# Kernel tuning notes

Measured on AMD Instinct MI355X. Metric: run time of the kernel, lower is better.

Reference implementation:

```python
import math
import jax, jax.numpy as jnp
from jax import lax
import numpy as np

D_MODEL = 1024
BATCH = 8
SEQ = 4096
DEPTH = 2

PLE_DIM = 256
D_FF = 2816
RMS_EPS = 1e-6
N_NORMS = 8

A_GROUPS = 4
A_WIDTH = 256
A_GROUP_DIM = A_WIDTH // A_GROUPS
A_CHUNK = 128

B_GROUPS = 4
B_WIDTH = 256
B_GROUP_DIM = B_WIDTH // B_GROUPS
CONV_W = 4
LRU_C = 8.0

C_HEADS = 8
C_KV_GROUPS = 2
C_HPG = C_HEADS // C_KV_GROUPS
HEAD_DIM = 64
C_WIDTH = C_HEADS * HEAD_DIM
KV_W = C_KV_GROUPS * HEAD_DIM
CMP_LEN = 32
CMP_STRIDE = 16
CMP_HIDDEN = 128
SEL_LEN = 64
SEL_TOP = 16
WINDOW = 512
Q_BLOCK = 64
FORCE_SCORE = 1e4
NEG = -1e30

N_BUCKETS = 32
MAX_DISTANCE = 1024

D_MIX = A_WIDTH + B_WIDTH + C_WIDTH
IN_SPLITS = (A_WIDTH, A_WIDTH, B_WIDTH, B_WIDTH, C_WIDTH, KV_W, KV_W, KV_W, KV_W, KV_W, KV_W, C_HEADS, C_HEADS, C_HEADS)
N_IN = 2 * A_WIDTH + 2 * B_WIDTH + C_WIDTH + 6 * KV_W + 3 * C_HEADS


def rmsnorm(x, g):
    xf = x.astype(jnp.float32)
    y = xf * lax.rsqrt(jnp.mean(xf * xf, axis=-1, keepdims=True) + RMS_EPS)
    return (y * g.astype(jnp.float32)).astype(x.dtype)


def swiglu(x, wg, wu, wd):
    return (jax.nn.silu(x @ wg) * (x @ wu)) @ wd


def t5_bucket(dist):
    n = jnp.maximum(dist, 0)
    max_exact = N_BUCKETS // 2
    nf = jnp.maximum(n, max_exact).astype(jnp.float32)
    large = max_exact + (jnp.log(nf / max_exact) / math.log(MAX_DISTANCE / max_exact)
                         * (N_BUCKETS - max_exact)).astype(jnp.int32)
    large = jnp.minimum(large, N_BUCKETS - 1)
    return jnp.where(n < max_exact, n, large)


def spatial_gating(u, v, norm_g, w_s, b_s):
    bn, s, _ = u.shape
    nc = s // A_CHUNK
    v = rmsnorm(v, norm_g).reshape(bn, nc, A_CHUNK, A_GROUPS, A_GROUP_DIM)
    w = jnp.where(jnp.tril(jnp.ones((A_CHUNK, A_CHUNK), bool)), w_s, 0)
    mixed = jnp.einsum('gts,bcsgd->bctgd', w, v) + b_s.T[None, None, :, :, None]
    return u * mixed.reshape(bn, s, A_WIDTH)


def rg_lru_block(xb, gate, conv_w, conv_b, wa, ba, wx, bx, lam):
    bn, s, w = xb.shape
    xp = jnp.pad(xb, ((0, 0), (CONV_W - 1, 0), (0, 0)))
    xc = sum(xp[:, k:k + s] * conv_w[k] for k in range(CONV_W)) + conv_b
    xg = xc.reshape(bn, s, B_GROUPS, B_GROUP_DIM)
    r = jax.nn.sigmoid(jnp.einsum('bsgi,gij->bsgj', xg, wa).reshape(bn, s, w) + ba)
    i = jax.nn.sigmoid(jnp.einsum('bsgi,gij->bsgj', xg, wx).reshape(bn, s, w) + bx)
    log_a = -LRU_C * r.astype(jnp.float32) * jax.nn.softplus(-lam.astype(jnp.float32))
    a = jnp.exp(log_a)
    b_in = jnp.sqrt(-jnp.expm1(2.0 * log_a)) * (i * xc).astype(jnp.float32)

    def combine(left, right):
        a1, b1 = left
        a2, b2 = right
        return a1 * a2, a2 * b1 + b2

    _, hs = lax.associative_scan(combine, (a, b_in), axis=1)
    return hs.astype(xb.dtype) * jax.nn.gelu(gate)


def compress(k, pos, w1, b1, w2, b2):
    bn, s, g, d = k.shape
    n_cmp = (s - CMP_LEN) // CMP_STRIDE + 1
    idx = jnp.arange(n_cmp)[:, None] * CMP_STRIDE + jnp.arange(CMP_LEN)[None, :]
    blk = k[:, idx] + pos[None, None, :, None, :]
    blk = jnp.moveaxis(blk, 3, 2).reshape(bn, n_cmp, g, CMP_LEN * d)
    return jax.nn.gelu(blk @ w1 + b1) @ w2 + b2


def nsa(q, kc_raw, vc_raw, ks, vs, kw, vw, gc, gs, gw, rel_bias, cmp_pos, cmp_w1, cmp_b1, cmp_w2, cmp_b2):
    bn, s = q.shape[:2]
    G, R, D = C_KV_GROUPS, C_HPG, HEAD_DIM
    n_cmp = (s - CMP_LEN) // CMP_STRIDE + 1
    n_sel = s // SEL_LEN
    top = min(SEL_TOP, n_sel)
    nq = s // Q_BLOCK
    scale = HEAD_DIM ** -0.5

    kc = compress(kc_raw, cmp_pos[0], cmp_w1[0], cmp_b1[0], cmp_w2[0], cmp_b2[0])
    vc = compress(vc_raw, cmp_pos[1], cmp_w1[1], cmp_b1[1], cmp_w2[1], cmp_b2[1])
    cs = jnp.arange(n_cmp) * CMP_STRIDE
    cmp_end = cs + CMP_LEN - 1
    ss = jnp.arange(n_sel) * SEL_LEN
    overlap = jnp.clip(jnp.minimum(cs[:, None] + CMP_LEN, ss[None] + SEL_LEN)
                       - jnp.maximum(cs[:, None], ss[None]), 0, None).astype(jnp.float32) / CMP_LEN
    ks_blk = ks.reshape(bn, n_sel, SEL_LEN, G, D).transpose(0, 3, 1, 2, 4)
    vs_blk = vs.reshape(bn, n_sel, SEL_LEN, G, D).transpose(0, 3, 1, 2, 4)
    kw_pad = jnp.pad(kw, ((0, 0), (WINDOW, 0), (0, 0), (0, 0)))
    vw_pad = jnp.pad(vw, ((0, 0), (WINDOW, 0), (0, 0), (0, 0)))
    rb_heads = rel_bias.astype(jnp.float32).reshape(N_BUCKETS, G, R)
    rb_grp = rb_heads.transpose(1, 0, 2)
    bi = jnp.arange(bn)[:, None, None, None]
    gi = jnp.arange(G)[None, None, :, None]
    gi5 = jnp.arange(G)[None, None, :, None, None]
    j_sel = jnp.arange(n_sel)

    def block_fn(args):
        c, qc = args
        t = c * Q_BLOCK + jnp.arange(Q_BLOCK)
        d_c = t[:, None] - cmp_end[None]
        ok_c = d_c >= 0
        lg = (jnp.einsum('btgrd,bngd->bgrtn', qc, kc).astype(jnp.float32) * scale
              + rb_heads[t5_bucket(d_c)].transpose(2, 3, 0, 1))
        p_c = jax.nn.softmax(jnp.where(ok_c, lg, NEG), axis=-1) * ok_c
        o_c = jnp.einsum('bgrtn,bngd->btgrd', p_c.astype(vc.dtype), vc)
        imp = jnp.einsum('bgrtn,nj->btgj', p_c, overlap)
        blk_t = (t // SEL_LEN)[None, :, None, None]
        forced = (j_sel == 0) | (j_sel == blk_t) | (j_sel == blk_t - 1)
        score = jnp.where(j_sel <= blk_t, jnp.where(forced, FORCE_SCORE, imp), -1.0)
        top_v, top_i = lax.top_k(score, top)
        kg = ks_blk[bi, gi, top_i]
        vg = vs_blk[bi, gi, top_i]
        tok = top_i[..., None] * SEL_LEN + jnp.arange(SEL_LEN)
        d_s = t[None, :, None, None, None] - tok
        ok_s = (d_s >= 0) & (top_v >= 0.0)[..., None]
        bias_s = jnp.moveaxis(rb_grp[gi5, t5_bucket(d_s)], -1, 3)
        lg = jnp.einsum('btgrd,btgkld->btgrkl', qc, kg).astype(jnp.float32) * scale + bias_s
        lg = jnp.where(ok_s[:, :, :, None], lg, NEG)
        p_s = jax.nn.softmax(lg.reshape(bn, Q_BLOCK, G, R, top * SEL_LEN), axis=-1).reshape(lg.shape)
        o_s = jnp.einsum('btgrkl,btgkld->btgrd', p_s.astype(vg.dtype), vg)
        kwc = lax.dynamic_slice_in_dim(kw_pad, c * Q_BLOCK, Q_BLOCK + WINDOW, axis=1)
        vwc = lax.dynamic_slice_in_dim(vw_pad, c * Q_BLOCK, Q_BLOCK + WINDOW, axis=1)
        spos = c * Q_BLOCK - WINDOW + jnp.arange(Q_BLOCK + WINDOW)
        d_w = t[:, None] - spos[None]
        ok_w = (d_w >= 0) & (d_w < WINDOW) & (spos[None] >= 0)
        lg = (jnp.einsum('btgrd,bsgd->bgrts', qc, kwc).astype(jnp.float32) * scale
              + rb_heads[t5_bucket(d_w)].transpose(2, 3, 0, 1))
        p_w = jax.nn.softmax(jnp.where(ok_w, lg, NEG), axis=-1)
        o_w = jnp.einsum('bgrts,bsgd->btgrd', p_w.astype(vwc.dtype), vwc)
        return o_c, o_s, o_w

    q_blocks = jnp.moveaxis(q.reshape(bn, nq, Q_BLOCK, G, R, D), 1, 0)
    o_c, o_s, o_w = lax.map(block_fn, (jnp.arange(nq), q_blocks))

    def unblock(o):
        return jnp.moveaxis(o, 0, 1).reshape(bn, s, C_HEADS, D)

    out = (jax.nn.sigmoid(gc)[..., None] * unblock(o_c)
           + jax.nn.sigmoid(gs)[..., None] * unblock(o_s)
           + jax.nn.sigmoid(gw)[..., None] * unblock(o_w))
    return out.reshape(bn, s, C_WIDTH)


def setup_inputs(seed: int = 0) -> dict:
    key = jax.random.key(seed)
    ks = jax.random.split(key, 26)
    L = DEPTH

    def nrm(k, shape, scale):
        return jax.random.normal(k, shape, jnp.float32) * scale

    lam_u = jax.random.uniform(ks[17], (L, B_WIDTH), jnp.float32, 0.9, 0.999)
    lam_s = lam_u ** (1.0 / LRU_C)
    return {
        "x": nrm(ks[0], (BATCH, SEQ, D_MODEL), 1.0),
        "p": nrm(ks[1], (L, BATCH, SEQ, PLE_DIM), 1.0),
        "rel_bias": nrm(ks[2], (N_BUCKETS, C_HEADS), 0.2),
        "norm_g": 1.0 + nrm(ks[3], (L, N_NORMS, D_MODEL), 0.05),
        "ffn_w_gate": nrm(ks[4], (L, 2, D_MODEL, D_FF), D_MODEL ** -0.5),
        "ffn_w_up": nrm(ks[5], (L, 2, D_MODEL, D_FF), D_MODEL ** -0.5),
        "ffn_w_down": nrm(ks[6], (L, 2, D_FF, D_MODEL), D_FF ** -0.5),
        "w_in": nrm(ks[7], (L, D_MODEL, N_IN), D_MODEL ** -0.5),
        "w_out": nrm(ks[8], (L, D_MIX, D_MODEL), D_MIX ** -0.5),
        "sgu_norm_g": 1.0 + nrm(ks[9], (L, A_WIDTH), 0.05),
        "sgu_w": nrm(ks[10], (L, A_GROUPS, A_CHUNK, A_CHUNK), A_CHUNK ** -0.5),
        "sgu_b": 1.0 + nrm(ks[11], (L, A_GROUPS, A_CHUNK), 0.1),
        "conv_w": nrm(ks[12], (L, CONV_W, B_WIDTH), CONV_W ** -0.5),
        "conv_b": nrm(ks[13], (L, B_WIDTH), 0.01),
        "lru_wa": nrm(ks[14], (L, B_GROUPS, B_GROUP_DIM, B_GROUP_DIM), B_GROUP_DIM ** -0.5),
        "lru_ba": nrm(ks[15], (L, B_WIDTH), 0.01),
        "lru_wx": nrm(ks[16], (L, B_GROUPS, B_GROUP_DIM, B_GROUP_DIM), B_GROUP_DIM ** -0.5),
        "lru_bx": nrm(ks[18], (L, B_WIDTH), 0.01),
        "lru_lambda": jnp.log(lam_s) - jnp.log1p(-lam_s),
        "cmp_pos": nrm(ks[19], (L, 2, CMP_LEN, HEAD_DIM), 0.02),
        "cmp_w1": nrm(ks[20], (L, 2, CMP_LEN * HEAD_DIM, CMP_HIDDEN), (CMP_LEN * HEAD_DIM) ** -0.5),
        "cmp_b1": nrm(ks[21], (L, 2, CMP_HIDDEN), 0.01),
        "cmp_w2": nrm(ks[22], (L, 2, CMP_HIDDEN, HEAD_DIM), CMP_HIDDEN ** -0.5),
        "cmp_b2": nrm(ks[23], (L, 2, HEAD_DIM), 0.01),
        "ple_w_gate": nrm(ks[24], (L, D_MODEL, D_MODEL), D_MODEL ** -0.5),
        "ple_w_proj": nrm(ks[25], (L, PLE_DIM, D_MODEL), PLE_DIM ** -0.5),
    }


def reference(x, p, rel_bias, norm_g, ffn_w_gate, ffn_w_up, ffn_w_down, w_in, w_out,
              sgu_norm_g, sgu_w, sgu_b, conv_w, conv_b, lru_wa, lru_ba, lru_wx, lru_bx, lru_lambda,
              cmp_pos, cmp_w1, cmp_b1, cmp_w2, cmp_b2, ple_w_gate, ple_w_proj):
    bn, s, _ = x.shape
    split_points = np.cumsum(IN_SPLITS)[:-1].tolist()
    h = x
    for i in range(DEPTH):
        g = norm_g[i]
        f = swiglu(rmsnorm(h, g[0]), ffn_w_gate[i, 0], ffn_w_up[i, 0], ffn_w_down[i, 0])
        h = h + 0.5 * rmsnorm(f, g[1])
# ... rest of the reference not shown
```

## Files before the change

kernel.hip:

```cpp
#include <hip/hip_runtime.h>
#include <hip/hip_cooperative_groups.h>
#include <cstdint>
#include <cstdio>
namespace cg = cooperative_groups;

#ifndef MK_FUSED
#define MK_FUSED 1
#endif

typedef unsigned short bf16_t;
typedef short bf16x8 __attribute__((ext_vector_type(8)));
typedef short bf16x4 __attribute__((ext_vector_type(4)));
typedef float f32x4 __attribute__((ext_vector_type(4)));
typedef unsigned long long u64;
typedef unsigned u32x4 __attribute__((ext_vector_type(4)));
typedef unsigned u32x2 __attribute__((ext_vector_type(2)));

constexpr int M_TOK = 32768, DM = 1024, DFF = 2816, NGU = 5632, NIN = 2328, LDZ = 2560, SEQ = 4096;
constexpr int NPHASE = 27;
constexpr int ZC_AU = 0, ZC_AV = 256, ZC_BX = 512, ZC_BG = 768, ZC_Q = 1024, ZC_KC = 1536, ZC_VC = 1664, ZC_KS = 1792, ZC_VS = 1920,
              ZC_KW = 2048, ZC_VW = 2176, ZC_GC = 2304, ZC_GS = 2312, ZC_GW = 2320;

constexpr size_t SZ_WGU = (size_t)NGU * 1024 * 2, SZ_WD = (size_t)1024 * DFF * 2, SZ_WIN = (size_t)LDZ * 1024 * 2, SZ_SQ = (size_t)1024 * 1024 * 2,
                 SZ_WPP = (size_t)1024 * 256 * 2, SZ_CW1 = (size_t)128 * 2048 * 2;
// ... 28 lines not shown
#define TIDX opaque_tid()
#define HTID (opaque_tid() & 255)
#define HBLK (opaque_tid() >> 8)
__device__ __forceinline__ float bf2f(bf16_t v) { return __uint_as_float(((unsigned)v) << 16); }
__device__ __forceinline__ bf16_t f2bf(float f) { unsigned u = __float_as_uint(f); u += 0x7fffu + ((u >> 16) & 1u); return (bf16_t)(u >> 16); }
__device__ __forceinline__ unsigned pk2(float lo, float hi) { unsigned r; asm("v_cvt_pk_bf16_f32 %0, %1, %2" : "=v"(r) : "v"(lo), "v"(hi)); return r; }
__device__ __forceinline__ float sigm(float x) { return __builtin_amdgcn_rcpf(1.f + __expf(-x)); }
__device__ __forceinline__ float gelu_t(float x) { float u = 0.7978845608028654f * (x + 0.044715f * x * x * x); return x * __builtin_amdgcn_rcpf(1.f + __expf(-2.f * u)); }
__device__ __forceinline__ float silu_f(float x) { return x * __builtin_amdgcn_rcpf(1.f + __expf(-x)); }
__device__ __forceinline__ f32x4 mfma16(bf16x8 a, bf16x8 b, f32x4 c) { return __builtin_amdgcn_mfma_f32_16x16x32_bf16(a, b, c, 0, 0, 0); }
__device__ __forceinline__ void glds16(const void* g, void* l) {
  __builtin_amdgcn_global_load_lds((const __attribute__((address_space(1))) unsigned*)g, (__attribute__((address_space(3))) unsigned*)l, 16, 0, 0);
}
__device__ __forceinline__ f32x4 zero4() { f32x4 z; asm volatile("v_mov_b32 %0, 0\n\tv_mov_b32 %1, 0\n\tv_mov_b32 %2, 0\n\tv_mov_b32 %3, 0" : "=v"(z[0]), "=v"(z[1]), "=v"(z[2]), "=v"(z[3])); return z; }
__device__ __forceinline__ float wave_sum(float v) {
#pragma unroll
  for (int o = 32; o > 0; o >>= 1) v += __shfl_xor(v, o);
  return v;
}
__device__ __forceinline__ void unpack8(const u32x4 u, float* f) {
  f[0] = __uint_as_float(u.x << 16); f[1] = __uint_as_float(u.x & 0xffff0000u);
  f[2] = __uint_as_float(u.y << 16); f[3] = __uint_as_float(u.y & 0xffff0000u);
  f[4] = __uint_as_float(u.z << 16); f[5] = __uint_as_float(u.z & 0xffff0000u);
  f[6] = __uint_as_float(u.w << 16); f[7] = __uint_as_float(u.w & 0xffff0000u);
}

__device__ __forceinline__ void tr_cvt_tile(const float* __restrict__ src, int N, int K, bf16_t* __restrict__ dst, int ldd, int rs, int ro, int tile, bool active, float* lds) {
  const int ntn = (N + 63) >> 6, tk = tile / ntn, tn = tile - tk * ntn, k0 = tk * 64, n0 = tn * 64, tid = HTID;
#pragma unroll
  for (int ps = 0; ps < 4; ++ps) {
    const int i = ps * 16 + (tid >> 4), j = (tid & 15) * 4;
    float4 v = make_float4(0.f, 0.f, 0.f, 0.f);
    if (active && n0 + j < N) v = *(const float4*)(src + (size_t)(k0 + i) * N + n0 + j);
    float* d = lds + i * 65 + j; d[0] = v.x; d[1] = v.y; d[2] = v.z; d[3] = v.w;
  }
  __syncthreads();
  const int j = tid >> 2, kq = tid & 3, n = n0 + j;
  if (active && n < N) {
    unsigned w[8];
#pragma unroll
    for (int q = 0; q < 8; ++q) w[q] = pk2(lds[(kq * 16 + 2 * q) * 65 + j], lds[(kq * 16 + 2 * q + 1) * 65 + j]);
    bf16_t* o = dst + (size_t)((n >> 4) * rs + (n & 15) + ro) * ldd + k0 + kq * 16;
    *(uint4*)o = make_uint4(w[0], w[1], w[2], w[3]);
    *(uint4*)(o + 8) = make_uint4(w[4], w[5], w[6], w[7]);
  }
  __syncthreads();
}
__device__ __forceinline__ void tr_cvt(const float* src, int N, int K, bf16_t* dst, int ldd, int rs, int ro, char* ldsc) {
  const int nt = ((N + 63) >> 6) * (K >> 6), hb = HBLK;
  float* lds = (float*)(ldsc + hb * 65536);
  for (int t0 = blockIdx.x * 2; t0 < nt; t0 += gridDim.x * 2) tr_cvt_tile(src, N, K, dst, ldd, rs, ro, t0 + hb, t0 + hb < nt, lds);
}

__device__ __forceinline__ void resnorm_phase(const float* hin, float* hout, const float* f, float scale, const float* gpost, const float* gpre, bf16_t* a) {
  const int tid = TIDX, lane = tid & 63;
  for (int row = blockIdx.x * 8 + (tid >> 6); row < M_TOK; row += gridDim.x * 8) {
    float4 hv[4];
#pragma unroll
    for (int i = 0; i < 4; ++i) hv[i] = *(const float4*)(hin + (size_t)row * 1024 + i * 256 + lane * 4);
    if (f) {
      float4 fv[4]; float ss = 0.f;
#pragma unroll
      for (int i = 0; i < 4; ++i) { fv[i] = *(const float4*)(f + (size_t)row * 1024 + i * 256 + lane * 4); ss += fv[i].x * fv[i].x + fv[i].y * fv[i].y + fv[i].z * fv[i].z + fv[i].w * fv[i].w; }
      ss = wave_sum(ss);
      const float r = rsqrtf(ss * (1.f / 1024.f) + 1e-6f) * scale;
#pragma unroll
      for (int i = 0; i < 4; ++i) { const float4 g = *(const float4*)(gpost + i * 256 + lane * 4);
        hv[i].x += fv[i].x * r * g.x; hv[i].y += fv[i].y * r * g.y; hv[i].z += fv[i].z * r * g.z; hv[i].w += fv[i].w * r * g.w; }
    }
#pragma unroll
    for (int i = 0; i < 4; ++i) *(float4*)(hout + (size_t)row * 1024 + i * 256 + lane * 4) = hv[i];
    if (a) {
      float ss = 0.f;
#pragma unroll
      for (int i = 0; i < 4; ++i) ss += hv[i].x * hv[i].x + hv[i].y * hv[i].y + hv[i].z * hv[i].z + hv[i].w * hv[i].w;
      ss = wave_sum(ss);
      const float r = rsqrtf(ss * (1.f / 1024.f) + 1e-6f);
#pragma unroll
      for (int i = 0; i < 4; ++i) { const float4 g = *(const float4*)(gpre + i * 256 + lane * 4);
        uint2 o; o.x = pk2(hv[i].x * r * g.x, hv[i].y * r * g.y); o.y = pk2(hv[i].z * r * g.z, hv[i].w * r * g.w);
        *(uint2*)(a + (size_t)row * 1024 + i * 256 + lane * 4) = o; }
    }
  }
}

__device__ __forceinline__ void prep_phase(const Params& P, char* ldsc) {
  char* ws = P.ws;
  for (int l = 0; l < 2; ++l) {
    for (int j = 0; j < 2; ++j) {
      const int lj = l * 2 + j;
      bf16_t* wgu = (bf16_t*)(ws + OFF_WGU + lj * SZ_WGU);
      tr_cvt(P.ffn_wg + (size_t)lj * 1024 * DFF, DFF, 1024, wgu, 1024, 32, 0, ldsc);
      tr_cvt(P.ffn_wu + (size_t)lj * 1024 * DFF, DFF, 1024, wgu, 1024, 32, 16, ldsc);
      tr_cvt(P.ffn_wd + (size_t)lj * DFF * 1024, 1024, DFF, (bf16_t*)(ws + OFF_WD + lj * SZ_WD), DFF, 16, 0, ldsc);
      tr_cvt(P.cmp_w1 + (size_t)lj * 2048 * 128, 128, 2048, (bf16_t*)(ws + OFF_CW1 + lj * SZ_CW1), 2048, 16, 0, ldsc);
    }
    tr_cvt(P.w_in + (size_t)l * 1024 * NIN, NIN, 1024, (bf16_t*)(ws + OFF_WIN + l * SZ_WIN), 1024, 16, 0, ldsc);
    tr_cvt(P.w_out + (size_t)l * 1024 * 1024, 1024, 1024, (bf16_t*)(ws + OFF_WOUT + l * SZ_SQ), 1024, 16, 0, ldsc);
    tr_cvt(P.ple_wg + (size_t)l * 1024 * 1024, 1024, 1024, (bf16_t*)(ws + OFF_WPG + l * SZ_SQ), 1024, 16, 0, ldsc);
    tr_cvt(P.ple_wp + (size_t)l * 256 * 1024, 1024, 256, (bf16_t*)(ws + OFF_WPP + l * SZ_WPP), 256, 16, 0, ldsc);
    for (int g = 0; g < 4; ++g) {
      tr_cvt(P.lru_wa + (size_t)(l * 4 + g) * 4096, 64, 64, (bf16_t*)(ws + OFF_WAT) + (l * 4 + g) * 4096, 64, 16, 0, ldsc);
      tr_cvt(P.lru_wx + (size_t)(l * 4 + g) * 4096, 64, 64, (bf16_t*)(ws + OFF_WXT) + (l * 4 + g) * 4096, 64, 16, 0, ldsc);
    }
  }
  const int tid = TIDX, gtid = blockIdx.x * 512 + tid, gn = gridDim.x * 512;
  for (int i = gtid; i < 2 * (LDZ - NIN) * 1024 / 8; i += gn) {
    const int l = i / ((LDZ - NIN) * 128), r = i - l * ((LDZ - NIN) * 128);
    *(uint4*)((bf16_t*)(ws + OFF_WIN + l * SZ_WIN) + (size_t)NIN * 1024 + (size_t)r * 8) = make_uint4(0, 0, 0, 0);
  }
  for (int i = gtid; i < 2 * 4 * 128 * 128; i += gn) { const int t = (i >> 7) & 127, s2 = i & 127; ((bf16_t*)(ws + OFF_SGUW))[i] = (s2 <= t) ? f2bf(P.sgu_w[i]) : (bf16_t)0; }
  for (int i = gtid; i < 2 * M_TOK * 256 / 4; i += gn) { const float4 v = ((const float4*)P.p)[i]; uint2 o; o.x = pk2(v.x, v.y); o.y = pk2(v.z, v.w); ((uint2*)(ws + OFF_PBF))[i] = o; }
  {
    float* lds = (float*)(ldsc + HBLK * 65536);
    for (int u = blockIdx.x; u < 4; u += gridDim.x) {
      const int t2 = HTID, kq = t2 >> 5, jq = t2 & 31;
      const float* w1 = P.cmp_w1 + (size_t)u * 2048 * 128; const float* pos = P.cmp_pos + (size_t)u * 2048;
      float4 sacc = make_float4(0.f, 0.f, 0.f, 0.f);
      for (int k = kq * 256; k < kq * 256 + 256; ++k) { const float pv = pos[k]; const float4 w = *(const float4*)(w1 + (size_t)k * 128 + jq * 4); sacc.x += pv * w.x; sacc.y += pv * w.y; sacc.z += pv * w.z; sacc.w += pv * w.w; }
      __syncthreads();
      lds[kq * 128 + jq * 4 + 0] = sacc.x; lds[kq * 128 + jq * 4 + 1] = sacc.y; lds[kq * 128 + jq * 4 + 2] = sacc.z; lds[kq * 128 + jq * 4 + 3] = sacc.w;
      __syncthreads();
      if (t2 < 128) { float t = P.cmp_b1[u * 128 + t2]; for (int q = 0; q < 8; ++q) t += lds[q * 128 + t2]; ((float*)(ws + OFF_CB1))[u * 128 + t2] = t; }
      __syncthreads();
    }
  }
  resnorm_phase(P.x, P.out, nullptr, 0.f, nullptr, P.norm_g, (bf16_t*)(ws + OFF_A));
}

constexpr int G8_HT = 128 * 64;
__device__ __forceinline__ int g8_lds_byte(int r, int c) { const int st = (r >> 4) * 2 + (c >> 5), rr = r & 15, cc = c & 31, ob = rr * 64 + cc * 2; return st * 1024 + (ob ^ (((ob >> 9) & 1) << 5)); }
__device__ __forceinline__ void g8_stage_rc(int b, int& R, int& C) { const int st = b / 1024, sb = b % 1024, swz = sb ^ (((sb >> 9) & 1) << 5); R = (st >> 1) * 16 + swz / 64; C = (st & 1) * 32 + (swz % 64) / 2; }

__device__ __forceinline__ void gemm_core(f32x4 (&acc)[2][2][4][2], const bf16_t* __restrict__ A, int lda, const bf16_t* __restrict__ Bt, int ldb, int K, char* ldsc) {
  bf16_t* shm = (bf16_t*)ldsc;
  const int tid = TIDX, wid = tid >> 6, lane = tid & 63, wr = wid >> 2, wc = wid & 3, fr = lane & 15, fq = lane >> 4;
  int sr0, sc0;
  g8_stage_rc(tid * 16, sr0, sc0);
  const bf16_t* gA0 = A + (size_t)sr0 * lda + sc0;
  const bf16_t* gB0 = Bt + (size_t)sr0 * ldb + sc0;
  const size_t a64 = (size_t)64 * lda, b64 = (size_t)64 * ldb;
  const int lane_off = (fr * 64 + fq * 16) ^ ((((fr * 64 + fq * 16) >> 9) & 1) << 5);
  const char* ldA = ldsc + wr * 8192 + lane_off;
  const char* ldB = ldsc + 65536 + wc * 4096 + lane_off;
#define SA(b, h) (shm + ((b) * 2 + (h)) * G8_HT)
#define SB(b, h) (shm + (4 + (b) * 2 + (h)) * G8_HT)
#define STAGE_A(P, h, kt) { const bf16_t* g_ = gA0 + (size_t)(h) * 2 * a64 + (kt) * 64; glds16(g_, (char*)(P) + tid * 16); glds16(g_ + a64, (char*)(P) + tid * 16 + 8192); }
#define STAGE_B(P, h, kt) { const bf16_t* g_ = gB0 + (size_t)(h) * 2 * b64 + (kt) * 64; glds16(g_, (char*)(P) + tid * 16); glds16(g_ + b64, (char*)(P) + tid * 16 + 8192); }
#define LDA(dst, b, h) _Pragma("unroll") for (int m = 0; m < 4; ++m) _Pragma("unroll") for (int k = 0; k < 2; ++k) \
    dst[m][k] = *reinterpret_cast<const bf16x8*>(ldA + ((b) * 2 + (h)) * 16384 + (m * 2 + k) * 1024)
#define LDB(dst, b, h) _Pragma("unroll") for (int n = 0; n < 2; ++n) _Pragma("unroll") for (int k = 0; k < 2; ++k) \
    dst[n][k] = *reinterpret_cast<const bf16x8*>(ldB + ((b) * 2 + (h)) * 16384 + (n * 2 + k) * 1024)
#define MMA(ai, bj, At_, Bt_) do { __builtin_amdgcn_s_setprio(1); \
    _Pragma("unroll") for (int m = 0; m < 4; ++m) _Pragma("unroll") for (int n = 0; n < 2; ++n) _Pragma("unroll") for (int k = 0; k < 2; ++k) \
      acc[ai][bj][m][n] = mfma16(Bt_[n][k], At_[m][k], acc[ai][bj][m][n]); \
    __builtin_amdgcn_s_setprio(0); } while (0)
#define WAIT_V(n) asm volatile("s_waitcnt vmcnt(" #n ")" ::: "memory")
#define WAIT_L(n) asm volatile("s_waitcnt lgkmcnt(" #n ")" ::: "memory")
#define BAR __builtin_amdgcn_s_barrier()
#define SCHED __builtin_amdgcn_sched_barrier(0)
  bf16x8 At[4][2], B0[2][2], B1[2][2];
  const int nt = K >> 6;
  STAGE_B(SB(0, 0), 0, 0); STAGE_A(SA(0, 0), 0, 0);
  STAGE_B(SB(0, 1), 1, 0); STAGE_A(SA(0, 1), 1, 0);
  if (wr == 1) BAR;
  WAIT_V(4); BAR;
  STAGE_B(SB(1, 0), 0, 1); STAGE_A(SA(1, 0), 0, 1); STAGE_B(SB(1, 1), 1, 1);
  WAIT_V(6); BAR;
#pragma nounroll
  for (int t = 0; t < nt - 2; t += 2) {
    LDB(B0, 0, 0); SCHED; LDA(At, 0, 0); STAGE_A(SA(1, 1), 1, t + 1);
    WAIT_L(8); BAR; WAIT_L(0); MMA(0, 0, At, B0); BAR; SCHED;
    LDB(B1, 0, 1); STAGE_B(SB(0, 0), 0, t + 2);
    BAR; WAIT_L(0); MMA(0, 1, At, B1); BAR;
    LDA(At, 0, 1); STAGE_A(SA(0, 0), 0, t + 2);
    BAR; WAIT_L(0); MMA(1, 0, At, B0); BAR; SCHED;
    STAGE_B(SB(0, 1), 1, t + 2);
    WAIT_V(6); BAR; MMA(1, 1, At, B1); BAR;
    LDB(B0, 1, 0); SCHED; LDA(At, 1, 0); STAGE_A(SA(0, 1), 1, t + 2);
    WAIT_L(8); BAR; WAIT_L(0); MMA(0, 0, At, B0); BAR; SCHED;
// ... 37 lines not shown
  }
}

#define GEMM_LANE const int tid_ = TIDX, lane_ = tid_ & 63, wid_ = tid_ >> 6, wr = wid_ >> 2, wc = wid_ & 3, fr = lane_ & 15, fq = lane_ >> 4
#define GEMM_EPI_LOOP _Pragma("unroll") for (int ai = 0; ai < 2; ++ai) _Pragma("unroll") for (int m = 0; m < 4; ++m) _Pragma("unroll") for (int bj = 0; bj < 2; ++bj)

__device__ __forceinline__ void gemm_up_phase(const bf16_t* a, const bf16_t* wgu, bf16_t* act, char* lds) {
  gemm_sched(NGU / 256, [&](int tm, int tn) {
    f32x4 acc[2][2][4][2];
    _Pragma("unroll") for (int i0 = 0; i0 < 2; ++i0) _Pragma("unroll") for (int i1 = 0; i1 < 2; ++i1) _Pragma("unroll") for (int i2 = 0; i2 < 4; ++i2) _Pragma("unroll") for (int i3 = 0; i3 < 2; ++i3) acc[i0][i1][i2][i3] = zero4();
    gemm_core(acc, a + (size_t)tm * 256 * 1024, 1024, wgu + (size_t)tn * 256 * 1024, 1024, 1024, lds);
    GEMM_LANE;
    GEMM_EPI_LOOP {
      const int row = tm * 256 + ai * 128 + wr * 64 + m * 16 + fr;
      const int col = tn * 128 + bj * 64 + wc * 16 + 4 * fq;
      const f32x4 g = acc[ai][bj][m][0], u = acc[ai][bj][m][1];
      uint2 o; o.x = pk2(silu_f(g[0]) * u[0], silu_f(g[1]) * u[1]); o.y = pk2(silu_f(g[2]) * u[2], silu_f(g[3]) * u[3]);
      *(uint2*)(act + (size_t)row * DFF + col) = o;
    }
  });
}

__device__ __forceinline__ void gemm_f32_phase(const bf16_t* A, int lda, const bf16_t* Bt, int K, float* out, char* lds) {
  gemm_sched(4, [&](int tm, int tn) {
    f32x4 acc[2][2][4][2];
    _Pragma("unroll") for (int i0 = 0; i0 < 2; ++i0) _Pragma("unroll") for (int i1 = 0; i1 < 2; ++i1) _Pragma("unroll") for (int i2 = 0; i2 < 4; ++i2) _Pragma("unroll") for (int i3 = 0; i3 < 2; ++i3) acc[i0][i1][i2][i3] = zero4();
    gemm_core(acc, A + (size_t)tm * 256 * lda, lda, Bt + (size_t)tn * 256 * K, K, K, lds);
    GEMM_LANE;
    GEMM_EPI_LOOP {
      const int row = tm * 256 + ai * 128 + wr * 64 + m * 16 + fr;
#pragma unroll
      for (int n = 0; n < 2; ++n) *(f32x4*)(out + (size_t)row * 1024 + tn * 256 + bj * 128 + wc * 32 + n * 16 + 4 * fq) = acc[ai][bj][m][n];
    }
  });
}

__device__ __forceinline__ void gemm_bf16_phase(const bf16_t* A, int lda, const bf16_t* Bt, int K, int TN, bf16_t* out, int ldo, char* lds) {
  gemm_sched(TN, [&](int tm, int tn) {
    f32x4 acc[2][2][4][2];
    _Pragma("unroll") for (int i0 = 0; i0 < 2; ++i0) _Pragma("unroll") for (int i1 = 0; i1 < 2; ++i1) _Pragma("unroll") for (int i2 = 0; i2 < 4; ++i2) _Pragma("unroll") for (int i3 = 0; i3 < 2; ++i3) acc[i0][i1][i2][i3] = zero4();
    gemm_core(acc, A + (size_t)tm * 256 * lda, lda, Bt + (size_t)tn * 256 * K, K, K, lds);
    GEMM_LANE;
    GEMM_EPI_LOOP {
      const int row = tm * 256 + ai * 128 + wr * 64 + m * 16 + fr;
#pragma unroll
      for (int n = 0; n < 2; ++n) {
        uint2 o; o.x = pk2(acc[ai][bj][m][n][0], acc[ai][bj][m][n][1]); o.y = pk2(acc[ai][bj][m][n][2], acc[ai][bj][m][n][3]);
        *(uint2*)(out + (size_t)row * ldo + tn * 256 + bj * 128 + wc * 32 + n * 16 + 4 * fq) = o;
      }
    }
  });
}

__device__ __forceinline__ void gemm_ple_phase(const bf16_t* a, const bf16_t* wpg, const bf16_t* pp, float* out, char* lds) {
  gemm_sched(4, [&](int tm, int tn) {
    f32x4 acc[2][2][4][2];
    _Pragma("unroll") for (int i0 = 0; i0 < 2; ++i0) _Pragma("unroll") for (int i1 = 0; i1 < 2; ++i1) _Pragma("unroll") for (int i2 = 0; i2 < 4; ++i2) _Pragma("unroll") for (int i3 = 0; i3 < 2; ++i3) acc[i0][i1][i2][i3] = zero4();
    gemm_core(acc, a + (size_t)tm * 256 * 1024, 1024, wpg + (size_t)tn * 256 * 1024, 1024, 1024, lds);
    GEMM_LANE;
    GEMM_EPI_LOOP {
      const int row = tm * 256 + ai * 128 + wr * 64 + m * 16 + fr;
#pragma unroll
      for (int n = 0; n < 2; ++n) {
        const int col = tn * 256 + bj * 128 + wc * 32 + n * 16 + 4 * fq;
        const u32x2 pv = *(const u32x2*)(pp + (size_t)row * 1024 + col);
        const f32x4 av = acc[ai][bj][m][n];
        f32x4 o;
        o[0] = sigm(av[0]) * __uint_as_float(pv.x << 16); o[1] = sigm(av[1]) * __uint_as_float(pv.x & 0xffff0000u);
        o[2] = sigm(av[2]) * __uint_as_float(pv.y << 16); o[3] = sigm(av[3]) * __uint_as_float(pv.y & 0xffff0000u);
        *(f32x4*)(out + (size_t)row * 1024 + col) = o;
      }
    }
  });
}

__device__ __forceinline__ void mixA_item(const Params& P, int layer, int idx, const bf16_t* z, bf16_t* y, char* lds) {
  const int g = idx & 3, bc = idx >> 2, tok0 = bc * 128;
  const int tid = HTID, lane = tid & 63, w = tid >> 6, fr = lane & 15, fq = lane >> 4;
  bf16_t* vT = (bf16_t*)lds;
  const float* ng = P.sgu_ng + layer * 256;
  {
    const int s = tid >> 1, half = tid & 1;
    const bf16_t* zr = z + (size_t)(tok0 + s) * LDZ + ZC_AV;
    float ss = 0.f;
#pragma unroll 4
    for (int i = 0; i < 16; ++i) { float v[8]; unpack8(*(const u32x4*)(zr + half * 128 + i * 8), v);
#pragma unroll
      for (int e = 0; e < 8; ++e) { const float t = gelu_t(v[e]); ss += t * t; } }
    ss += __shfl_xor(ss, 1);
    const float rs = rsqrtf(ss * (1.f / 256.f) + 1e-6f);
#pragma unroll
    for (int i = 0; i < 4; ++i) { float v[8]; unpack8(*(const u32x4*)(zr + g * 64 + half * 32 + i * 8), v);
#pragma unroll
      for (int e = 0; e < 8; ++e) { const int d = half * 32 + i * 8 + e; vT[d * 136 + s] = f2bf(gelu_t(v[e]) * rs * ng[g * 64 + d]); } }
  }
  __syncthreads();
  const bf16_t* W = (const bf16_t*)(P.ws + OFF_SGUW) + (size_t)((layer * 4 + g) * 128) * 128;
  f32x4 acc[2][4] = {};
  for (int ks = 0; ks <= w; ++ks) {
    bf16x8 wf[2], vf[4];
#pragma unroll
    for (int tm = 0; tm < 2; ++tm) wf[tm] = *(const bf16x8*)(W + (size_t)(32 * w + tm * 16 + fr) * 128 + ks * 32 + 8 * fq);
#pragma unroll
    for (int dn = 0; dn < 4; ++dn) vf[dn] = *(const bf16x8*)(vT + (dn * 16 + fr) * 136 + ks * 32 + 8 * fq);
#pragma unroll
    for (int tm = 0; tm < 2; ++tm)
#pragma unroll
      for (int dn = 0; dn < 4; ++dn) acc[tm][dn] = mfma16(vf[dn], wf[tm], acc[tm][dn]);
  }
#pragma unroll
  for (int tm = 0; tm < 2; ++tm) {
    const int t = 32 * w + tm * 16 + fr;
    const float bias = P.sgu_b[(layer * 4 + g) * 128 + t];
#pragma unroll
    for (int dn = 0; dn < 4; ++dn) {
      const int d = dn * 16 + 4 * fq;
      const uint2 uu = *(const uint2*)(z + (size_t)(tok0 + t) * LDZ + ZC_AU + g * 64 + d);
      const float u0 = gelu_t(__uint_as_float(uu.x << 16)), u1 = gelu_t(__uint_as_float(uu.x & 0xffff0000u)),
                  u2 = gelu_t(__uint_as_float(uu.y << 16)), u3 = gelu_t(__uint_as_float(uu.y & 0xffff0000u));
      uint2 o; o.x = pk2(u0 * (acc[tm][dn][0] + bias), u1 * (acc[tm][dn][1] + bias)); o.y = pk2(u2 * (acc[tm][dn][2] + bias), u3 * (acc[tm][dn][3] + bias));
      *(uint2*)(y + (size_t)(tok0 + t) * 1024 + g * 64 + d) = o;
    }
  }
// ... 98 lines not shown
  for (int i = 0; i < 16; ++i) {
    const size_t o = (tokb + i) * 256 + g * 64 + j;
    const float h = hsl[o] + Pc[o] * H;
    const float gt = bf2f(z[(tokb + i) * LDZ + ZC_BG + g * 64 + j]);
    y[(tokb + i) * 1024 + 256 + g * 64 + j] = f2bf(h * gelu_t(gt));
  }
}

__device__ __forceinline__ void compress_item(const Params& P, int layer, int idx, const bf16_t* z, bf16_t* kcv, char* lds) {
  const int nb = idx & 7, g = (idx >> 3) & 1, b = (idx >> 4) & 7, kv = idx >> 7;
  const int tid = HTID, lane = tid & 63, w = tid >> 6, fr = lane & 15, fq = lane >> 4;
  const int n0 = nb * 32, col = (kv ? ZC_VC : ZC_KC) + g * 64;
  const bf16_t* w1t = (const bf16_t*)(P.ws + OFF_CW1 + (size_t)(layer * 2 + kv) * SZ_CW1);
  float* hid = (float*)lds;
  f32x4 acc[2][2] = {};
  const bf16_t* zb[2]; const bf16_t* wb[2];
#pragma unroll
  for (int nf = 0; nf < 2; ++nf) { int n = n0 + nf * 16 + fr; if (n > 254) n = 254; zb[nf] = z + ((size_t)b * SEQ + 16 * n) * LDZ + col + 8 * fq; }
#pragma unroll
  for (int jf = 0; jf < 2; ++jf) wb[jf] = w1t + (size_t)(32 * w + jf * 16 + fr) * 2048 + 8 * fq;
#pragma unroll 4
  for (int ks = 0; ks < 64; ++ks) {
    const int l = ks >> 1, d0 = (ks & 1) * 32;
    bf16x8 xf[2], wf[2];
#pragma unroll
    for (int nf = 0; nf < 2; ++nf) xf[nf] = *(const bf16x8*)(zb[nf] + (size_t)l * LDZ + d0);
#pragma unroll
    for (int jf = 0; jf < 2; ++jf) wf[jf] = *(const bf16x8*)(wb[jf] + ks * 32);
#pragma unroll
    for (int jf = 0; jf < 2; ++jf)
#pragma unroll
      for (int nf = 0; nf < 2; ++nf) acc[jf][nf] = mfma16(wf[jf], xf[nf], acc[jf][nf]);
  }
  const float* cb1 = (const float*)(P.ws + OFF_CB1) + (layer * 2 + kv) * 128;
#pragma unroll
  for (int jf = 0; jf < 2; ++jf)
#pragma unroll
    for (int nf = 0; nf < 2; ++nf)
#pragma unroll
      for (int e = 0; e < 4; ++e) { const int j = 32 * w + jf * 16 + 4 * fq + e; hid[(nf * 16 + fr) * 129 + j] = gelu_t(acc[jf][nf][e] + cb1[j]); }
  __syncthreads();
  {
    const int n = tid >> 3, d0 = (tid & 7) * 8;
    const float* w2 = P.cmp_w2 + (size_t)(layer * 2 + kv) * 128 * 64 + d0;
    const float* b2 = P.cmp_b2 + (layer * 2 + kv) * 64 + d0;
    float o[8];
#pragma unroll
    for (int e = 0; e < 8; ++e) o[e] = b2[e];
    for (int j = 0; j < 128; ++j) {
      const float hv = hid[n * 129 + j]; const float4 wa = *(const float4*)(w2 + j * 64), wb2 = *(const float4*)(w2 + j * 64 + 4);
      o[0] += hv * wa.x; o[1] += hv * wa.y; o[2] += hv * wa.z; o[3] += hv * wa.w; o[4] += hv * wb2.x; o[5] += hv * wb2.y; o[6] += hv * wb2.z; o[7] += hv * wb2.w;
    }
    const bool valid = (n0 + n) < 255;
    uint4 ov = valid ? make_uint4(pk2(o[0], o[1]), pk2(o[2], o[3]), pk2(o[4], o[5]), pk2(o[6], o[7])) : make_uint4(0, 0, 0, 0);
    *(uint4*)(kcv + ((size_t)((kv * 8 + b) * 2 + g) * 256 + n0 + n) * 64 + d0) = ov;
  }
  __syncthreads();
}

constexpr int NSA_KT = 0, NSA_VT = 16384, NSA_T = 33792, NSA_TW = NSA_T + 4 * 4160 * 4, NSA_IMP = NSA_TW + 4 * 640 * 4, NSA_WU = NSA_IMP + 2 * 16640;
constexpr int LDS_ST = 147456;
constexpr float LOG2E = 1.4426950408889634f;

__device__ __forceinline__ void nsa_tables(const Params& P, int g, char* lds) {
  float* T = (float*)(lds + NSA_T);
  float* TW = (float*)(lds + NSA_TW);
  const int tid = TIDX;
  for (int i = tid; i < 4160; i += 512) {
    const int n = i - 64;
    int bk = n;
    if (n >= 16) bk = 16 + (n >= 21) + (n >= 27) + (n >= 35) + (n >= 46) + (n >= 59) + (n >= 77) + (n >= 99) + (n >= 128) + (n >= 166) + (n >= 216) + (n >= 280) + (n >= 363) + (n >= 470) + (n >= 609) + (n >= 790);
#pragma unroll
    for (int r = 0; r < 4; ++r) {
      const float v = n >= 0 ? P.rel_bias[bk * 8 + g * 4 + r] * LOG2E : -__builtin_inff();
      T[r * 4160 + i] = v;
      if (i < 640) TW[r * 640 + i] = (n < 512) ? v : -__builtin_inff();
    }
  }
  __syncthreads();
}

struct KVRegs { u32x4 k0, v0; };
__device__ __forceinline__ void kv_gload(KVRegs& r, const bf16_t* kb, const bf16_t* vb, size_t stride) {
  const int tid = TIDX, row = tid >> 3, cq = tid & 7;
  r.k0 = *(const u32x4*)(kb + row * stride + cq * 8); r.v0 = *(const u32x4*)(vb + row * stride + cq * 8);
}
__device__ __forceinline__ void kv_lwrite(const KVRegs& r, char* lds, int buf) {
  const int tid = TIDX, row = tid >> 3, cq = tid & 7;
  char* kt = lds + NSA_KT + buf * 8192 + row * 128;
  *(u32x4*)(kt + ((cq ^ (row & 7)) << 4)) = r.k0;
  bf16_t* vt = (bf16_t*)(lds + NSA_VT + buf * 8704) + (cq * 8) * 68 + row;
#pragma unroll
  for (int i = 0; i < 4; ++i) { vt[(2 * i) * 68] = (bf16_t)(r.v0[i] & 0xffffu); vt[(2 * i + 1) * 68] = (bf16_t)(r.v0[i] >> 16); }
}

template <int MODE>
__device__ __forceinline__ void nsa_compute(int cur, int buf, int t, int hl, u64 mymask, const bf16x8 (&Qf)[2][2], f32x4 (&O)[4][2], float (&m)[2], float (&l)[2],
                                            const float (&inv)[2], float* impw, char* lds) {
  const int lane = TIDX & 63, fr = lane & 15, fq = lane >> 4;
  const char* kt = lds + NSA_KT + buf * 8192;
  const bf16_t* vt = (const bf16_t*)(lds + NSA_VT + buf * 8704);
  const bool selok = (MODE == 2) ? (((mymask >> cur) & 1ull) != 0ull) : true;
  const float* tb = (MODE == 3) ? (const float*)(lds + NSA_TW) + hl * 640 : (const float*)(lds + NSA_T) + hl * 4160;
  constexpr int TS = (MODE == 3) ? 640 : 4160;
  const int base = (MODE <= 1) ? (t - 31 - 16 * (cur * 64 + 4 * fq) + 64) : (t - cur * 64 - 4 * fq + 64);
#pragma unroll
  for (int s2 = 0; s2 < 2; ++s2) {
// ... 153 lines not shown
  u64 mymask = 0ull, wU = 0ull;
  const float* imp0 = (const float*)(lds + NSA_IMP) + qg * (16 * 65);
  const float* imp1 = imp0 + 4 * (16 * 65);
  for (int qq = 0; qq < 16; ++qq) {
    const float sv = imp0[qq * 65 + lane] + imp1[qq * 65 + lane];
    const int j = lane;
    const bool forced = (j == 0) | (j == c) | (j == c - 1);
    const float sc = (j <= c) ? (forced ? 1e4f : sv) : -1.0f;
    int rank = 0;
#pragma unroll 16
    for (int k = 0; k < 64; ++k) { const float sk = __int_as_float(__builtin_amdgcn_readlane(__float_as_int(sc), k)); rank += ((sk > sc) || (sk == sc && k < j)) ? 1 : 0; }
    const bool sel = (rank < 16) && (sc >= 0.f);
    const u64 mk = __ballot(sel);
    if (fr == qq) mymask = mk;
    wU |= mk;
  }
  u64* WU = (u64*)(lds + NSA_WU);
  if (lane == 0) WU[w8] = wU;
  __syncthreads();
  const u64 U = WU[0] | WU[1] | WU[2] | WU[3];
  for (int br = 0; br < 2; ++br) {
    NSA_RESET();
    int zg;
    if (br == 0) {
      nsa_branch<2>(0, 0, U, z + tokb * LDZ + ZC_KS + g * 64, z + tokb * LDZ + ZC_VS + g * 64, LDZ, t, hp * 2, mymask, Qf, O, m, l, inv, impw, lds);
      zg = ZC_GS;
    } else {
      const int kt0 = c > 8 ? c - 8 : 0;
      nsa_branch<3>(kt0, c - kt0 + 1, 0ull, z + tokb * LDZ + ZC_KW + g * 64, z + tokb * LDZ + ZC_VW + g * 64, LDZ, t, hp * 2, 0ull, Qf, O, m, l, inv, impw, lds);
      zg = ZC_GW;
    }
#pragma unroll
    for (int r = 0; r < 2; ++r) {
      float lt = l[r]; lt += __shfl_xor(lt, 16); lt += __shfl_xor(lt, 32);
      const float gt = sigm(bf2f(zq[zg + hb + r])) * (lt > 0.f ? 1.f / lt : 0.f);
#pragma unroll
      for (int df = 0; df < 4; ++df) {
        bf16_t* yp = yo + r * 64 + df * 16;
        const u32x2 pr = *(const u32x2*)yp;
        u32x2 o; o.x = pk2(__uint_as_float(pr.x << 16) + O[df][r][0] * gt, __uint_as_float(pr.x & 0xffff0000u) + O[df][r][1] * gt);
        o.y = pk2(__uint_as_float(pr.y << 16) + O[df][r][2] * gt, __uint_as_float(pr.y & 0xffff0000u) + O[df][r][3] * gt);
        *(u32x2*)yp = o;
      }
    }
  }
  __syncthreads();
}

__device__ __forceinline__ void run_phase(const Params& P, int ph, char* lds) {
  char* ws = P.ws;
  asm volatile("" : "+s"(ws));
  bf16_t* abuf = (bf16_t*)(ws + OFF_A);
  bf16_t* big = (bf16_t*)(ws + OFF_BIG);
  float* fbuf = (float*)(ws + OFF_F);
  float* hsl = fbuf; float* Pc = fbuf + (size_t)M_TOK * 256;
  bf16_t* kcv = (bf16_t*)(ws + OFF_KC);
  float* carryP = (float*)(ws + OFF_CARRY); float* carryH = carryP + 8 * 4 * 64 * 64;
  if (ph == 0) { prep_phase(P, lds); return; }
  const int layer = (ph - 1) / 13, sp = (ph - 1) % 13;
  const float* ng = P.norm_g + (size_t)layer * 8 * 1024;
#ifdef ONLY_SP
  if (sp != ONLY_SP) return;
#endif
  switch (sp) {
    case 0: case 8: {
      const int lj = layer * 2 + (sp == 8);
      gemm_up_phase(abuf, (const bf16_t*)(ws + OFF_WGU + lj * SZ_WGU), big, lds);
    } break;
    case 1: case 9: {
      const int lj = layer * 2 + (sp == 9);
      gemm_f32_phase(big, DFF, (const bf16_t*)(ws + OFF_WD + lj * SZ_WD), DFF, fbuf, lds);
    } break;
    case 2: resnorm_phase(P.out, P.out, fbuf, 0.5f, ng + 1 * 1024, ng + 2 * 1024, abuf); break;
    case 3: gemm_bf16_phase(abuf, 1024, (const bf16_t*)(ws + OFF_WIN + layer * SZ_WIN), 1024, LDZ / 256, big, LDZ, lds); break;
    case 4: {
      const int hb = HBLK; char* hl = lds + hb * 65536;
      for (int it = blockIdx.x * 2 + hb; it < 256; it += gridDim.x * 2) compress_item(P, layer, it, big, kcv, hl);
      for (int it = blockIdx.x * 2 + hb; it < 1024; it += gridDim.x * 2) mixA_item(P, layer, it, big, abuf, hl);
      for (int it = blockIdx.x * 2 + hb; it < 2048; it += gridDim.x * 2) mixB1_item(P, layer, it, big, hsl, Pc, carryP, carryH, hl);
    } break;
    case 5: {
      nsa_tables(P, blockIdx.x & 1, lds);
      for (int it = blockIdx.x; it < 1024; it += gridDim.x) {
        const int rnd = it / 256, pos = it % 256;
        const int c = (rnd & 1) ? (rnd >> 1) * 16 + (pos >> 4) : 63 - (rnd >> 1) * 16 - (pos >> 4);
        const int bg = pos & 15;
        nsa_item(P, bg >> 1, bg & 1, c, big, kcv, abuf, lds);
      }
      const int hb = HBLK;
      for (int it = blockIdx.x * 2 + hb; it < 2048; it += gridDim.x * 2) mixB2_item(it, big, hsl, Pc, carryP, carryH, abuf);
    } break;
    case 6: gemm_f32_phase(abuf, 1024, (const bf16_t*)(ws + OFF_WOUT + layer * SZ_SQ), 1024, fbuf, lds); break;
    case 7: resnorm_phase(P.out, P.out, fbuf, 1.0f, ng + 3 * 1024, ng + 4 * 1024, abuf); break;
    case 10:
      gemm_bf16_phase((const bf16_t*)(ws + OFF_PBF) + (size_t)layer * M_TOK * 256, 256, (const bf16_t*)(ws + OFF_WPP + layer * SZ_WPP), 256, 4, big, 1024, lds);
      resnorm_phase(P.out, P.out, fbuf, 0.5f, ng + 5 * 1024, ng + 6 * 1024, abuf);
      break;
    case 11: gemm_ple_phase(abuf, (const bf16_t*)(ws + OFF_WPG + layer * SZ_SQ), big, fbuf, lds); break;
    case 12: resnorm_phase(P.out, P.out, fbuf, 1.0f, ng + 7 * 1024, layer == 0 ? P.norm_g + 8 * 1024 : nullptr, layer == 0 ? abuf : nullptr); break;
  }
}

#define XB_TMO      128
#define XB_XCNT(j)  (256  + 64 * (j))
#define XB_XSUB(j)  (1280 + 64 * (j))
#define XB_XGEN(j)  (2304 + 64 * (j))
#define XB_TOP      3328
#define XB_TOPGEN   3392
#define XCD_BAR_WORDS 3456
#define XB_SPIN_CAP (1u << 20)
#define LAS __attribute__((address_space(3)))
__device__ __forceinline__ unsigned xb_ld(unsigned* p)              { return __hip_atomic_load(p, __ATOMIC_RELAXED, __HIP_MEMORY_SCOPE_AGENT); }
__device__ __forceinline__ unsigned xb_add(unsigned* p, unsigned v) { return __hip_atomic_fetch_add(p, v, __ATOMIC_RELAXED, __HIP_MEMORY_SCOPE_AGENT); }
__device__ __forceinline__ unsigned xb_xcc_id() { return (unsigned)__builtin_amdgcn_s_getreg((3 << 11) | 20) & 0xFu; }
#define XB_SPIN(cond, bar) do { unsigned _sp = 0; while (cond) { __builtin_amdgcn_s_sleep(1); \
    if ((++_sp & 255u) == 0u) { if (xb_ld(&(bar)[XB_TMO])) break; if (_sp > XB_SPIN_CAP) { atomicAdd(&(bar)[XB_TMO], 1u); break; } } } } while (0)
struct XcdBarrier { unsigned* bar; unsigned x; volatile LAS unsigned* st; };
__device__ __forceinline__ XcdBarrier xcd_barrier_post(unsigned* bar, volatile LAS unsigned* st) {
    XcdBarrier b; b.bar = bar; b.x = xb_xcc_id(); b.st = st;
    if (threadIdx.x == 0) (void)xb_add(&bar[XB_XCNT(b.x)], 1u);
    return b;
}
__device__ __forceinline__ void xcd_barrier_complete(unsigned* bar, unsigned x, unsigned& nloc, unsigned& nx) {
    const unsigned G = gridDim.x * gridDim.y * gridDim.z;
    unsigned sum, cnt, mine, sp = 0u;
    for (;;) {
        sum = 0u; cnt = 0u; mine = 0u;
#pragma unroll
        for (unsigned j = 0; j < 16; ++j) { const unsigned c = xb_ld(&bar[XB_XCNT(j)]); sum += c; cnt += (c > 0u) ? 1u : 0u; mine = (j == x) ? c : mine; }
        if (sum == G) break;
        __builtin_amdgcn_s_sleep(1);
        if ((++sp & 255u) == 0u) { if (xb_ld(&bar[XB_TMO])) break; if (sp > XB_SPIN_CAP) { atomicAdd(&bar[XB_TMO], 1u); break; } }
    }
    nloc = mine > 0u ? mine : 1u; nx = cnt > 0u ? cnt : 1u;
}
__device__ __forceinline__ void xcd_barrier(const XcdBarrier& b) {
    asm volatile("s_waitcnt vmcnt(0)" ::: "memory");
    __syncthreads();
    if (threadIdx.x == 0) {
        unsigned* bar = b.bar;
        __builtin_amdgcn_s_waitcnt(0);
        unsigned nloc = b.st[0], nx = b.st[1];
        if (nloc == 0u) { xcd_barrier_complete(bar, b.x, nloc, nx); b.st[0] = nloc; b.st[1] = nx; }
        const unsigned old = xb_add(&bar[XB_XSUB(b.x)], 1u);
        const unsigned gen = old / nloc;
// ... 66 lines not shown
```

Measured before the change: 5.982 ms.

## Store sub-layer outputs in bf16 and software-pipeline residual norm rows

The down-projection, output-projection and PLE GEMMs now write bf16 instead of fp32 into the shared buffer, which halves that write traffic and the matching read in the residual-norm phases. The residual-norm phase is restructured to prefetch the next row's data into registers while the current row is processed. The prep phase no longer writes a copy of x into the output; layer 0's first residual reads x directly. Rounding sub-layer outputs to bf16 before the RMSNorm adds some numerical error.

```diff
diff --git a/kernel.hip b/kernel.hip
--- a/kernel.hip
+++ b/kernel.hip
@@ -104,35 +104,60 @@
   for (int t0 = blockIdx.x * 2; t0 < nt; t0 += gridDim.x * 2) tr_cvt_tile(src, N, K, dst, ldd, rs, ro, t0 + hb, t0 + hb < nt, lds);
 }
 
-__device__ __forceinline__ void resnorm_phase(const float* hin, float* hout, const float* f, float scale, const float* gpost, const float* gpre, bf16_t* a) {
-  const int tid = TIDX, lane = tid & 63;
-  for (int row = blockIdx.x * 8 + (tid >> 6); row < M_TOK; row += gridDim.x * 8) {
-    float4 hv[4];
-#pragma unroll
-    for (int i = 0; i < 4; ++i) hv[i] = *(const float4*)(hin + (size_t)row * 1024 + i * 256 + lane * 4);
-    if (f) {
-      float4 fv[4]; float ss = 0.f;
-#pragma unroll
-      for (int i = 0; i < 4; ++i) { fv[i] = *(const float4*)(f + (size_t)row * 1024 + i * 256 + lane * 4); ss += fv[i].x * fv[i].x + fv[i].y * fv[i].y + fv[i].z * fv[i].z + fv[i].w * fv[i].w; }
-      ss = wave_sum(ss);
-      const float r = rsqrtf(ss * (1.f / 1024.f) + 1e-6f) * scale;
-#pragma unroll
-      for (int i = 0; i < 4; ++i) { const float4 g = *(const float4*)(gpost + i * 256 + lane * 4);
-        hv[i].x += fv[i].x * r * g.x; hv[i].y += fv[i].y * r * g.y; hv[i].z += fv[i].z * r * g.z; hv[i].w += fv[i].w * r * g.w; }
-    }
-#pragma unroll
-    for (int i = 0; i < 4; ++i) *(float4*)(hout + (size_t)row * 1024 + i * 256 + lane * 4) = hv[i];
-    if (a) {
-      float ss = 0.f;
-#pragma unroll
-      for (int i = 0; i < 4; ++i) ss += hv[i].x * hv[i].x + hv[i].y * hv[i].y + hv[i].z * hv[i].z + hv[i].w * hv[i].w;
-      ss = wave_sum(ss);
-      const float r = rsqrtf(ss * (1.f / 1024.f) + 1e-6f);
-#pragma unroll
-      for (int i = 0; i < 4; ++i) { const float4 g = *(const float4*)(gpre + i * 256 + lane * 4);
-        uint2 o; o.x = pk2(hv[i].x * r * g.x, hv[i].y * r * g.y); o.y = pk2(hv[i].z * r * g.z, hv[i].w * r * g.w);
-        *(uint2*)(a + (size_t)row * 1024 + i * 256 + lane * 4) = o; }
-    }
+struct RowRegs { float4 h[4]; u32x2 f[4]; };
+__device__ __forceinline__ void rn_load(RowRegs& R, const float* hin, const bf16_t* f, int row, int lane) {
+#pragma unroll
+  for (int i = 0; i < 4; ++i) R.h[i] = *(const float4*)(hin + (size_t)row * 1024 + i * 256 + lane * 4);
+  if (f) {
+#pragma unroll
+    for (int i = 0; i < 4; ++i) R.f[i] = *(const u32x2*)(f + (size_t)row * 1024 + i * 256 + lane * 4);
+  }
+}
+__device__ __forceinline__ void rn_proc(RowRegs& R, float* hout, bool has_f, float scale, const float* gpost, const float* gpre, bf16_t* a, int row, int lane) {
+  if (has_f) {
+    float fv[4][4]; float ss = 0.f;
+#pragma unroll
+    for (int i = 0; i < 4; ++i) {
+      fv[i][0] = __uint_as_float(R.f[i].x << 16); fv[i][1] = __uint_as_float(R.f[i].x & 0xffff0000u);
+      fv[i][2] = __uint_as_float(R.f[i].y << 16); fv[i][3] = __uint_as_float(R.f[i].y & 0xffff0000u);
+      ss += fv[i][0] * fv[i][0] + fv[i][1] * fv[i][1] + fv[i][2] * fv[i][2] + fv[i][3] * fv[i][3];
+    }
+    ss = wave_sum(ss);
+    const float r = rsqrtf(ss * (1.f / 1024.f) + 1e-6f) * scale;
+#pragma unroll
+    for (int i = 0; i < 4; ++i) { const float4 g = *(const float4*)(gpost + i * 256 + lane * 4);
+      R.h[i].x += fv[i][0] * r * g.x; R.h[i].y += fv[i][1] * r * g.y; R.h[i].z += fv[i][2] * r * g.z; R.h[i].w += fv[i][3] * r * g.w; }
+  }
+  if (hout) {
+#pragma unroll
+    for (int i = 0; i < 4; ++i) *(float4*)(hout + (size_t)row * 1024 + i * 256 + lane * 4) = R.h[i];
+  }
+  if (a) {
+    float ss = 0.f;
+#pragma unroll
+    for (int i = 0; i < 4; ++i) ss += R.h[i].x * R.h[i].x + R.h[i].y * R.h[i].y + R.h[i].z * R.h[i].z + R.h[i].w * R.h[i].w;
+    ss = wave_sum(ss);
+    const float r = rsqrtf(ss * (1.f / 1024.f) + 1e-6f);
+#pragma unroll
+    for (int i = 0; i < 4; ++i) { const float4 g = *(const float4*)(gpre + i * 256 + lane * 4);
+      u32x2 o; o.x = pk2(R.h[i].x * r * g.x, R.h[i].y * r * g.y); o.y = pk2(R.h[i].z * r * g.z, R.h[i].w * r * g.w);
+      *(u32x2*)(a + (size_t)row * 1024 + i * 256 + lane * 4) = o; }
+  }
+}
+__device__ __forceinline__ void resnorm_phase(const float* hin, float* hout, const bf16_t* f, float scale, const float* gpost, const float* gpre, bf16_t* a) {
+  const int tid = TIDX, lane = tid & 63, stride = gridDim.x * 8;
+  int r0 = blockIdx.x * 8 + (tid >> 6), r1 = r0 + stride;
+  RowRegs A, B;
+  if (r0 < M_TOK) rn_load(A, hin, f, r0, lane);
+  for (;;) {
+    if (r0 >= M_TOK) break;
+    if (r1 < M_TOK) rn_load(B, hin, f, r1, lane);
+    rn_proc(A, hout, f != nullptr, scale, gpost, gpre, a, r0, lane);
+    r0 += 2 * stride;
+    if (r1 >= M_TOK) break;
+    if (r0 < M_TOK) rn_load(A, hin, f, r0, lane);
+    rn_proc(B, hout, f != nullptr, scale, gpost, gpre, a, r1, lane);
+    r1 += 2 * stride;
   }
 }
 
@@ -159,7 +184,7 @@
   const int tid = TIDX, gtid = blockIdx.x * 512 + tid, gn = gridDim.x * 512;
   for (int i = gtid; i < 2 * (LDZ - NIN) * 1024 / 8; i += gn) {
     const int l = i / ((LDZ - NIN) * 128), r = i - l * ((LDZ - NIN) * 128);
-    *(uint4*)((bf16_t*)(ws + OFF_WIN + l * SZ_WIN) + (size_t)NIN * 1024 + (size_t)r * 8) = make_uint4(0, 0, 0, 0);
+    *(f32x4*)((bf16_t*)(ws + OFF_WIN + l * SZ_WIN) + (size_t)NIN * 1024 + (size_t)r * 8) = zero4();
   }
   for (int i = gtid; i < 2 * 4 * 128 * 128; i += gn) { const int t = (i >> 7) & 127, s2 = i & 127; ((bf16_t*)(ws + OFF_SGUW))[i] = (s2 <= t) ? f2bf(P.sgu_w[i]) : (bf16_t)0; }
   for (int i = gtid; i < 2 * M_TOK * 256 / 4; i += gn) { const float4 v = ((const float4*)P.p)[i]; uint2 o; o.x = pk2(v.x, v.y); o.y = pk2(v.z, v.w); ((uint2*)(ws + OFF_PBF))[i] = o; }
@@ -177,7 +202,7 @@
       __syncthreads();
     }
   }
-  resnorm_phase(P.x, P.out, nullptr, 0.f, nullptr, P.norm_g, (bf16_t*)(ws + OFF_A));
+  resnorm_phase(P.x, nullptr, nullptr, 0.f, nullptr, P.norm_g, (bf16_t*)(ws + OFF_A));
 }
 
 constexpr int G8_HT = 128 * 64;
@@ -321,7 +346,7 @@
   });
 }
 
-__device__ __forceinline__ void gemm_ple_phase(const bf16_t* a, const bf16_t* wpg, const bf16_t* pp, float* out, char* lds) {
+__device__ __forceinline__ void gemm_ple_phase(const bf16_t* a, const bf16_t* wpg, const bf16_t* pp, bf16_t* out, char* lds) {
   gemm_sched(4, [&](int tm, int tn) {
     f32x4 acc[2][2][4][2];
     _Pragma("unroll") for (int i0 = 0; i0 < 2; ++i0) _Pragma("unroll") for (int i1 = 0; i1 < 2; ++i1) _Pragma("unroll") for (int i2 = 0; i2 < 4; ++i2) _Pragma("unroll") for (int i3 = 0; i3 < 2; ++i3) acc[i0][i1][i2][i3] = zero4();
@@ -334,10 +359,10 @@
         const int col = tn * 256 + bj * 128 + wc * 32 + n * 16 + 4 * fq;
         const u32x2 pv = *(const u32x2*)(pp + (size_t)row * 1024 + col);
         const f32x4 av = acc[ai][bj][m][n];
-        f32x4 o;
-        o[0] = sigm(av[0]) * __uint_as_float(pv.x << 16); o[1] = sigm(av[1]) * __uint_as_float(pv.x & 0xffff0000u);
-        o[2] = sigm(av[2]) * __uint_as_float(pv.y << 16); o[3] = sigm(av[3]) * __uint_as_float(pv.y & 0xffff0000u);
-        *(f32x4*)(out + (size_t)row * 1024 + col) = o;
+        u32x2 o;
+        o.x = pk2(sigm(av[0]) * __uint_as_float(pv.x << 16), sigm(av[1]) * __uint_as_float(pv.x & 0xffff0000u));
+        o.y = pk2(sigm(av[2]) * __uint_as_float(pv.y << 16), sigm(av[3]) * __uint_as_float(pv.y & 0xffff0000u));
+        *(u32x2*)(out + (size_t)row * 1024 + col) = o;
       }
     }
   });
@@ -542,7 +567,8 @@
       o[0] += hv * wa.x; o[1] += hv * wa.y; o[2] += hv * wa.z; o[3] += hv * wa.w; o[4] += hv * wb2.x; o[5] += hv * wb2.y; o[6] += hv * wb2.z; o[7] += hv * wb2.w;
     }
     const bool valid = (n0 + n) < 255;
-    uint4 ov = valid ? make_uint4(pk2(o[0], o[1]), pk2(o[2], o[3]), pk2(o[4], o[5]), pk2(o[6], o[7])) : make_uint4(0, 0, 0, 0);
+    uint4 ov = make_uint4(pk2(o[0], o[1]), pk2(o[2], o[3]), pk2(o[4], o[5]), pk2(o[6], o[7]));
+    if (!valid) { ov.x = 0u; ov.y = 0u; ov.z = 0u; ov.w = 0u; }
     *(uint4*)(kcv + ((size_t)((kv * 8 + b) * 2 + g) * 256 + n0 + n) * 64 + d0) = ov;
   }
   __syncthreads();
@@ -802,8 +828,8 @@
   asm volatile("" : "+s"(ws));
   bf16_t* abuf = (bf16_t*)(ws + OFF_A);
   bf16_t* big = (bf16_t*)(ws + OFF_BIG);
-  float* fbuf = (float*)(ws + OFF_F);
-  float* hsl = fbuf; float* Pc = fbuf + (size_t)M_TOK * 256;
+  bf16_t* fbuf = (bf16_t*)(ws + OFF_F);
+  float* hsl = (float*)(ws + OFF_F); float* Pc = hsl + (size_t)M_TOK * 256;
   bf16_t* kcv = (bf16_t*)(ws + OFF_KC);
   float* carryP = (float*)(ws + OFF_CARRY); float* carryH = carryP + 8 * 4 * 64 * 64;
   if (ph == 0) { prep_phase(P, lds); return; }
@@ -819,9 +845,9 @@
     } break;
     case 1: case 9: {
       const int lj = layer * 2 + (sp == 9);
-      gemm_f32_phase(big, DFF, (const bf16_t*)(ws + OFF_WD + lj * SZ_WD), DFF, fbuf, lds);
+      gemm_bf16_phase(big, DFF, (const bf16_t*)(ws + OFF_WD + lj * SZ_WD), DFF, 4, fbuf, 1024, lds);
     } break;
-    case 2: resnorm_phase(P.out, P.out, fbuf, 0.5f, ng + 1 * 1024, ng + 2 * 1024, abuf); break;
+    case 2: resnorm_phase(layer == 0 ? P.x : P.out, P.out, fbuf, 0.5f, ng + 1 * 1024, ng + 2 * 1024, abuf); break;
     case 3: gemm_bf16_phase(abuf, 1024, (const bf16_t*)(ws + OFF_WIN + layer * SZ_WIN), 1024, LDZ / 256, big, LDZ, lds); break;
     case 4: {
       const int hb = HBLK; char* hl = lds + hb * 65536;
@@ -840,7 +866,7 @@
       const int hb = HBLK;
       for (int it = blockIdx.x * 2 + hb; it < 2048; it += gridDim.x * 2) mixB2_item(it, big, hsl, Pc, carryP, carryH, abuf);
     } break;
-    case 6: gemm_f32_phase(abuf, 1024, (const bf16_t*)(ws + OFF_WOUT + layer * SZ_SQ), 1024, fbuf, lds); break;
+    case 6: gemm_bf16_phase(abuf, 1024, (const bf16_t*)(ws + OFF_WOUT + layer * SZ_SQ), 1024, 4, fbuf, 1024, lds); break;
     case 7: resnorm_phase(P.out, P.out, fbuf, 1.0f, ng + 3 * 1024, ng + 4 * 1024, abuf); break;
     case 10:
       gemm_bf16_phase((const bf16_t*)(ws + OFF_PBF) + (size_t)layer * M_TOK * 256, 256, (const bf16_t*)(ws + OFF_WPP + layer * SZ_WPP), 256, 4, big, 1024, lds);
```

After: 5.732 ms. 4.2% less time.
